# Performance work log

Hardware: AMD Instinct MI355X
Metric: run time of the kernel (lower is better)

Reference implementation:

```python
"""Hybrid interleaved decoder trunk: DEPTH layers, layer i uses token mixer (i mod 4) alone,
sandwiched by a macaron pair of half-step SwiGLU FFNs. Every sub-layer is pre-RMSNorm plus
adaLN shift/scale/gate from a per-sequence conditioning vector c.
  mixer 0: multi-scale causal pooling (PoolFormer style, windows 2/4/8/16 over 4 channel groups)
  mixer 1: forgetting attention (FoX) with QK-norm, swept over 128-query blocks
  mixer 2: S5 complex-diagonal state-space layer (64 groups of 16 channels, 64 complex states each)
  mixer 3: short gated convolution (y = W_out(B * conv3(C * W_in x)))
Inputs: x (BATCH, SEQ, D_MODEL), c (BATCH, D_MODEL) + parameters. Output: (BATCH, SEQ, D_MODEL).
"""
import math
import jax, jax.numpy as jnp
from jax import lax

D_MODEL = 1024
BATCH = 4
SEQ = 8192
DEPTH = 4

N_MIXERS = 4
D_FF = 2816
NORM_EPS = 1e-6
N_SUBLAYERS = 3
N_ADA = 3 * N_SUBLAYERS
POOL_WINDOWS = (2, 4, 8, 16)
POOL_GROUP = D_MODEL // len(POOL_WINDOWS)
POOL_MAX_W = max(POOL_WINDOWS)
FOX_HEADS = 16
FOX_HEAD_DIM = D_MODEL // FOX_HEADS
FOX_BLOCK = 128
S5_GROUP = 16
S5_GROUPS = D_MODEL // S5_GROUP
S5_STATE = 64
S5_DT_MIN = 1e-3
S5_DT_MAX = 1e-1
CONV_WIDTH = 3
LAYERS_PER_MIXER = tuple(len(range(m, DEPTH, N_MIXERS)) for m in range(N_MIXERS))


def rms_norm(x, gain):
    xf = x.astype(jnp.float32)
    y = xf * lax.rsqrt(jnp.mean(xf * xf, axis=-1, keepdims=True) + NORM_EPS)
    return (y * gain.astype(jnp.float32)).astype(x.dtype)


def adaln(x, gain, shift, scale):
    return rms_norm(x, gain) * (1.0 + scale[:, None, :]) + shift[:, None, :]


def swiglu(h, w_in, w_out):
    g, u = jnp.split(h @ w_in, 2, axis=-1)
    return (jax.nn.silu(g) * u) @ w_out


def pool_mixer(h, w_grp, scale):
    """Causal multi-scale pooling: group g -> trailing mean over POOL_WINDOWS[g] positions minus token,
    per-group linear map, per-channel scale. w_grp (4, Cg, Cg), scale (D,)."""
    b_, s_, d_ = h.shape
    hf = h.astype(jnp.float32)
    cs = jnp.cumsum(hf, axis=1)
    cs_pad = jnp.pad(cs, ((0, 0), (POOL_MAX_W, 0), (0, 0)))
    pos = jnp.arange(s_)
    outs = []
    for gi, w in enumerate(POOL_WINDOWS):
        sl = slice(gi * POOL_GROUP, (gi + 1) * POOL_GROUP)
        prev = cs_pad[:, POOL_MAX_W - w:POOL_MAX_W - w + s_, sl]
        cnt = jnp.minimum(pos + 1, w).astype(jnp.float32)[None, :, None]
        outs.append((cs[..., sl] - prev) / cnt - hf[..., sl])
    pooled = jnp.stack(outs, axis=2)
    mixed = jnp.einsum('bsgc,gcd->bsgd', pooled, w_grp.astype(jnp.float32))
    return (mixed.reshape(b_, s_, d_) * scale.astype(jnp.float32)).astype(h.dtype)


def fox_attention(h, w_in, b_f, q_gain, k_gain, w_o):
    """Forgetting attention. w_in (D, 3D+H): single combined q/k/v/forget-gate projection."""
    b_, s_, d_ = h.shape
    proj = h @ w_in
    q, k, v, f_logit = jnp.split(proj, [d_, 2 * d_, 3 * d_], axis=-1)
    q = rms_norm(q.reshape(b_, s_, FOX_HEADS, FOX_HEAD_DIM), q_gain) * (FOX_HEAD_DIM ** -0.5)
    k = rms_norm(k.reshape(b_, s_, FOX_HEADS, FOX_HEAD_DIM), k_gain)
    v = v.reshape(b_, s_, FOX_HEADS, FOX_HEAD_DIM)
    q, k, v = (t.transpose(0, 2, 1, 3) for t in (q, k, v))
    log_f = jax.nn.log_sigmoid((f_logit + b_f).astype(jnp.float32))
    cum_f = jnp.cumsum(log_f, axis=1).transpose(0, 2, 1)
    q_idx = jnp.arange(FOX_BLOCK)
    outs = []
    for blk in range(s_ // FOX_BLOCK):
        q0 = blk * FOX_BLOCK
        kv_end = q0 + FOX_BLOCK
        s = jnp.einsum('bhqd,bhkd->bhqk', q[:, :, q0:kv_end], k[:, :, :kv_end]).astype(jnp.float32)
        s = s + cum_f[:, :, q0:kv_end, None] - cum_f[:, :, None, :kv_end]
        mask = (q0 + q_idx)[:, None] >= jnp.arange(kv_end)[None, :]
        p = jax.nn.softmax(jnp.where(mask, s, -jnp.inf), axis=-1)
        outs.append(jnp.einsum('bhqk,bhkd->bhqd', p.astype(v.dtype), v[:, :, :kv_end]))
    o = jnp.concatenate(outs, axis=2).transpose(0, 2, 1, 3).reshape(b_, s_, d_)
    return o @ w_o


def s5_mixer(h, lam_re, lam_im, log_dt, b_re, b_im, c_re, c_im, d_skip, w_glu):
    """S5: per group g, x_t = Lbar x_{t-1} + Bbar u_t (ZOH), y = Re(C x) + D u, then weighted GLU.
    lam (G,N), log_dt (G,), B (G,N,I), C (G,I,N), d_skip (D,), w_glu (D,D)."""
    f32 = jnp.float32
    b_, s_, d_ = h.shape
    u = h.astype(f32).reshape(b_, s_, S5_GROUPS, S5_GROUP)
    dt = jnp.exp(log_dt.astype(f32))[:, None]
    ar, ai = lam_re.astype(f32), lam_im.astype(f32)
    mag = jnp.exp(ar * dt)
    lb_re, lb_im = mag * jnp.cos(ai * dt), mag * jnp.sin(ai * dt)
    den = ar * ar + ai * ai
    nr, ni = lb_re - 1.0, lb_im
    k_re = (nr * ar + ni * ai) / den
    k_im = (ni * ar - nr * ai) / den
    br, bi = b_re.astype(f32), b_im.astype(f32)
    bb_re = k_re[..., None] * br - k_im[..., None] * bi
    bb_im = k_re[..., None] * bi + k_im[..., None] * br
    x_re = jnp.einsum('bsgi,gni->sbgn', u, bb_re)
    x_im = jnp.einsum('bsgi,gni->sbgn', u, bb_im)
    a_re = jnp.broadcast_to(lb_re, (s_, 1) + lb_re.shape)
    a_im = jnp.broadcast_to(lb_im, (s_, 1) + lb_im.shape)

    def combine(e1, e2):
        a1r, a1i, b1r, b1i = e1
        a2r, a2i, b2r, b2i = e2
        return (a1r * a2r - a1i * a2i, a1r * a2i + a1i * a2r,
                a2r * b1r - a2i * b1i + b2r, a2r * b1i + a2i * b1r + b2i)

    _, _, st_re, st_im = lax.associative_scan(combine, (a_re, a_im, x_re, x_im), axis=0)
    y = (jnp.einsum('sbgn,gin->bsgi', st_re, c_re.astype(f32))
         - jnp.einsum('sbgn,gin->bsgi', st_im, c_im.astype(f32)))
    y = y + d_skip.astype(f32).reshape(S5_GROUPS, S5_GROUP) * u
    g = jax.nn.gelu(y.reshape(b_, s_, d_).astype(h.dtype))
    return g * jax.nn.sigmoid(g @ w_glu)


def short_conv_mixer(h, w_in, conv_w, w_out):
    """y = W_out(B * conv3(C * z)), [B, C, z] = h @ w_in; conv_w (3, 1, D) depthwise causal."""
    b_gate, c_gate, z = jnp.split(h @ w_in, 3, axis=-1)
    conv = lax.conv_general_dilated(c_gate * z, conv_w, window_strides=(1,),
                                    padding=((CONV_WIDTH - 1, 0),),
                                    dimension_numbers=('NWC', 'WIO', 'NWC'),
                                    feature_group_count=D_MODEL)
    return (b_gate * conv) @ w_out


def setup_inputs(seed: int = 0) -> dict:
    key = jax.random.key(seed)
    ks = iter(jax.random.split(key, 32))
    f32 = jnp.float32
    D = D_MODEL
    n_a, n_b, n_c, n_d = LAYERS_PER_MIXER

    def nrm(shape, std):
        return jax.random.normal(next(ks), shape, f32) * std

    x = nrm((BATCH, SEQ, D), 1.0)
    c = nrm((BATCH, D), 1.0)
    ada_w = nrm((DEPTH, D, N_ADA * D), 0.1 * D ** -0.5)
    ada_b = nrm((DEPTH, N_ADA * D), 0.01)
    norm_g = 1.0 + nrm((DEPTH, N_SUBLAYERS, D), 0.01)
    ffn_w_in = nrm((DEPTH, 2, D, 2 * D_FF), D ** -0.5)
    ffn_w_out = nrm((DEPTH, 2, D_FF, D), D_FF ** -0.5)
    pool_w = nrm((n_a, len(POOL_WINDOWS), POOL_GROUP, POOL_GROUP), POOL_GROUP ** -0.5)
    pool_scale = 1.0 + nrm((n_a, D), 0.02)
    fox_w_in = nrm((n_b, D, 3 * D + FOX_HEADS), D ** -0.5)
    fox_b_f = 2.0 + nrm((n_b, FOX_HEADS), 0.5)
    fox_q_gain = 1.0 + nrm((n_b, FOX_HEAD_DIM), 0.01)
    fox_k_gain = 1.0 + nrm((n_b, FOX_HEAD_DIM), 0.01)
    fox_w_o = nrm((n_b, D, D), D ** -0.5)
    n_idx = jnp.arange(S5_STATE, dtype=f32)
    s5_lam_re = -0.5 + nrm((n_c, S5_GROUPS, S5_STATE), 0.01)
    s5_lam_im = math.pi * n_idx + nrm((n_c, S5_GROUPS, S5_STATE), 0.01)
    s5_log_dt = jax.random.uniform(next(ks), (n_c, S5_GROUPS), f32,
                                   math.log(S5_DT_MIN), math.log(S5_DT_MAX))
    s5_b_re = nrm((n_c, S5_GROUPS, S5_STATE, S5_GROUP), (2 * S5_GROUP) ** -0.5)
    s5_b_im = nrm((n_c, S5_GROUPS, S5_STATE, S5_GROUP), (2 * S5_GROUP) ** -0.5)
    s5_c_re = nrm((n_c, S5_GROUPS, S5_GROUP, S5_STATE), 2.0 * S5_STATE ** -0.5)
    s5_c_im = nrm((n_c, S5_GROUPS, S5_GROUP, S5_STATE), 2.0 * S5_STATE ** -0.5)
    s5_d = nrm((n_c, D), 0.5)
    s5_w_glu = nrm((n_c, D, D), D ** -0.5)
    conv_w_in = nrm((n_d, D, 3 * D), D ** -0.5)
    conv_w = nrm((n_d, CONV_WIDTH, 1, D), CONV_WIDTH ** -0.5)
    conv_w_out = nrm((n_d, D, D), D ** -0.5)
    return {"x": x, "c": c, "ada_w": ada_w, "ada_b": ada_b, "norm_g": norm_g,
            "ffn_w_in": ffn_w_in, "ffn_w_out": ffn_w_out,
            "pool_w": pool_w, "pool_scale": pool_scale,
            "fox_w_in": fox_w_in, "fox_b_f": fox_b_f, "fox_q_gain": fox_q_gain,
            "fox_k_gain": fox_k_gain, "fox_w_o": fox_w_o,
            "s5_lam_re": s5_lam_re, "s5_lam_im": s5_lam_im, "s5_log_dt": s5_log_dt,
            "s5_b_re": s5_b_re, "s5_b_im": s5_b_im, "s5_c_re": s5_c_re, "s5_c_im": s5_c_im,
            "s5_d": s5_d, "s5_w_glu": s5_w_glu,
            "conv_w_in": conv_w_in, "conv_w": conv_w, "conv_w_out": conv_w_out}


def reference(x, c, ada_w, ada_b, norm_g, ffn_w_in, ffn_w_out, pool_w, pool_scale,
              fox_w_in, fox_b_f, fox_q_gain, fox_k_gain, fox_w_o,
              s5_lam_re, s5_lam_im, s5_log_dt, s5_b_re, s5_b_im, s5_c_re, s5_c_im,
              s5_d, s5_w_glu, conv_w_in, conv_w, conv_w_out):
    b_ = x.shape[0]
    cond = jax.nn.silu(c)
    for i in range(DEPTH):
        mod = (cond @ ada_w[i] + ada_b[i]).reshape(b_, N_SUBLAYERS, 3, D_MODEL)
        h = adaln(x, norm_g[i, 0], mod[:, 0, 0], mod[:, 0, 1])
        x = x + 0.5 * (1.0 + mod[:, 0, 2][:, None, :]) * swiglu(h, ffn_w_in[i, 0], ffn_w_out[i, 0])
        h = adaln(x, norm_g[i, 1], mod[:, 1, 0], mod[:, 1, 1])
        m, r = i % N_MIXERS, i // N_MIXERS
        if m == 0:
            y = pool_mixer(h, pool_w[r], pool_scale[r])
        elif m == 1:
            y = fox_attention(h, fox_w_in[r], fox_b_f[r], fox_q_gain[r], fox_k_gain[r], fox_w_o[r])
        elif m == 2:
            y = s5_mixer(h, s5_lam_re[r], s5_lam_im[r], s5_log_dt[r], s5_b_re[r], s5_b_im[r],
                         s5_c_re[r], s5_c_im[r], s5_d[r], s5_w_glu[r])
        else:
            y = short_conv_mixer(h, conv_w_in[r], conv_w[r], conv_w_out[r])
        x = x + (1.0 + mod[:, 1, 2][:, None, :]) * y
        h = adaln(x, norm_g[i, 2], mod[:, 2, 0], mod[:, 2, 1])
        x = x + 0.5 * (1.0 + mod[:, 2, 2][:, None, :]) * swiglu(h, ffn_w_in[i, 1], ffn_w_out[i, 1])
    return x
```

## Files before the change

### kernel.hip

```cpp
#include <hip/hip_runtime.h>
#include <hip/hip_cooperative_groups.h>
#include <cstdio>
#include <cstdint>
namespace cg = cooperative_groups;

#ifndef REPMASK
#define REPMASK 0
#endif
#ifndef MK_ONE_LAUNCH
#define MK_ONE_LAUNCH 1
#endif

#define LAS __attribute__((address_space(3)))
typedef unsigned short bf16_t;
typedef short bf16x8 __attribute__((ext_vector_type(8)));
typedef float f32x4 __attribute__((ext_vector_type(4)));
typedef float f32x2 __attribute__((ext_vector_type(2)));
typedef float f32x16 __attribute__((ext_vector_type(16)));
typedef unsigned u32x4 __attribute__((ext_vector_type(4)));
typedef unsigned u32x2 __attribute__((ext_vector_type(2)));
typedef __bf16 bf16x2_t __attribute__((ext_vector_type(2)));
typedef _Float16 h16x4 __attribute__((ext_vector_type(4)));

constexpr int D = 1024, BATCH = 4, SEQ = 8192, M = BATCH * SEQ, DFF = 2816, NMOD = 9 * D;
// ... 259 lines not shown
            asm volatile("" ::: "memory"); }
    }
};

struct EpiQKV {         static constexpr bool HAS_SS = true; static constexpr int NAUX = 2;
    bf16_t *Qo; float* logf; const float *qg, *kg, *bfv; const float* ss; const float* bias; const LAS float* ssl;
    __device__ __forceinline__ const float* aux(int k, const Unit& u, int lane) const {
        return k == 0 ? bias + (size_t)(u.pm >> 5) * NFOX + u.pn * 256 + 4 * lane : (lane < 16 ? qg + 4 * lane : kg + 4 * (lane & 15)); }
    __device__ __forceinline__ void operator()(AccRef acc, const Unit& u, int wr, int wc, int fr, int fq) const {
        const int row0 = u.pm * 256 + wr * 64 + fr;
        float r8[2][4]; load_r8_lds(ssl, wr, fr, fq, r8);
        f32x4 bgv[8];
        { const LAS float* bl = ssl + 4096 + wc * 32 + 8 * fq; const LAS float* gl = ssl + 4096 + 256 + (u.pn < 4 ? 0 : 64) + 8 * fq;
          bgv[0] = *(const LAS f32x4*)bl; bgv[1] = *(const LAS f32x4*)(bl + 4); bgv[2] = *(const LAS f32x4*)(bl + 128); bgv[3] = *(const LAS f32x4*)(bl + 132);
          bgv[4] = *(const LAS f32x4*)gl; bgv[5] = *(const LAS f32x4*)(gl + 4); bgv[6] = *(const LAS f32x4*)(gl + 32); bgv[7] = *(const LAS f32x4*)(gl + 36); }
        if (u.pn < 12) {
            const int which = u.pn >> 2, head = 4 * (u.pn & 3) + wc;
            bf16_t* dst = Qo + (size_t)which * ((WS_R3 - WS_R2) / 2);
            const float gs = which == 0 ? QSCALE : 1.0f;
#pragma unroll
            for (int ai = 0; ai < 2; ++ai)
#pragma unroll
                for (int m = 0; m < 4; ++m) {
                    const int row = row0 + ai * 128 + m * 16; const float r = r8[ai][m];
                    f32x4 v[2][2];
#pragma unroll
                    for (int bj = 0; bj < 2; ++bj)
#pragma unroll
                        for (int n = 0; n < 2; ++n) v[bj][n] = acc[ai][bj][m][n] * r + bgv[bj * 2 + n];
                    float rinv = 1.0f;
                    if (which < 2) { float sq = 0.f;
#pragma unroll
                        for (int bj = 0; bj < 2; ++bj)
#pragma unroll
                            for (int n = 0; n < 2; ++n) { const f32x4 a = v[bj][n]; sq += (a[0] * a[0] + a[1] * a[1]) + (a[2] * a[2] + a[3] * a[3]); }
                        sq += __shfl_xor(sq, 16); sq += __shfl_xor(sq, 32);
                        rinv = rsqrtf(sq * (1.0f / 64.0f) + EPS) * gs; }
                    bf16_t* rp = dst + (size_t)row * D + head * 64 + 8 * fq;
#pragma unroll
                    for (int bj = 0; bj < 2; ++bj) {
                        f32x4 g0 = {1.f, 1.f, 1.f, 1.f}, g1 = g0;
                        if (which < 2) { g0 = bgv[4 + bj * 2]; g1 = bgv[5 + bj * 2]; }
                        *(u32x4*)(rp + 32 * bj) = pack8(v[bj][0] * rinv * g0, v[bj][1] * rinv * g1); }
                    asm volatile("" ::: "memory");
                }
        } else if (wc == 0 && fq < 2) {
#pragma unroll
            for (int ai = 0; ai < 2; ++ai)
#pragma unroll
                for (int m = 0; m < 4; ++m) { const int row = row0 + ai * 128 + m * 16; const float r = r8[ai][m];
#pragma unroll
                    for (int n = 0; n < 2; ++n) { const f32x4 bb = *(const f32x4*)(bfv + 8 * fq + 4 * n) + bgv[n]; f32x4 v = acc[ai][0][m][n] * r + bb;
#pragma unroll
                        for (int j = 0; j < 4; ++j) v[j] = log_sigmoid(v[j]);
                        *(f32x4*)(logf + (size_t)row * 16 + 8 * fq + 4 * n) = v; } }
        }
    }
};

struct EpiConvIn {      static constexpr bool HAS_SS = true; static constexpr int NAUX = 1;
    bf16_t *CZ, *BG; const float* ss; const float* bias; const LAS float* ssl;
    __device__ __forceinline__ const float* aux(int, const Unit& u, int lane) const { return bias + (size_t)(u.pm >> 5) * (3 * D) + u.pn * 256 + 4 * lane; }
    __device__ __forceinline__ void operator()(AccRef acc, const Unit& u, int wr, int wc, int fr, int fq) const {
        const int row0 = u.pm * 256 + wr * 64 + fr;
        const LAS float* bl = ssl + 4096 + wc * 32 + 8 * fq;
        const f32x4 bv[2][2] = {{*(const LAS f32x4*)bl, *(const LAS f32x4*)(bl + 4)}, {*(const LAS f32x4*)(bl + 128), *(const LAS f32x4*)(bl + 132)}};
        float r8[2][4]; load_r8_lds(ssl, wr, fr, fq, r8);
        if (u.pn < 8) {
#pragma unroll
            for (int ai = 0; ai < 2; ++ai)
#pragma unroll
                for (int m = 0; m < 4; ++m) { const int row = row0 + ai * 128 + m * 16; const float r = r8[ai][m];
                    *(u32x4*)(CZ + (size_t)row * D + u.pn * 128 + wc * 32 + 8 * fq) = pack8((acc[ai][0][m][0] * r + bv[0][0]) * (acc[ai][1][m][0] * r + bv[1][0]), (acc[ai][0][m][1] * r + bv[0][1]) * (acc[ai][1][m][1] * r + bv[1][1])); }
        } else {
#pragma unroll
            for (int ai = 0; ai < 2; ++ai)
#pragma unroll
                for (int m = 0; m < 4; ++m) { const int row = row0 + ai * 128 + m * 16; const float r = r8[ai][m];
#pragma unroll
                    for (int bj = 0; bj < 2; ++bj)
                        *(u32x4*)(BG + (size_t)row * D + (u.pn - 8) * 256 + bj * 128 + wc * 32 + 8 * fq) = pack8(acc[ai][bj][m][0] * r + bv[bj][0], acc[ai][bj][m][1] * r + bv[bj][1]); }
        }
    }
};

__device__ __forceinline__ int colmap(int type, int r) {
    const int pn = r >> 8, c = r & 255;
    if (type == 1) return (c >> 7) * DFF + pn * 128 + (c & 127);
    if (type == 2) return r < 3072 ? pn * 256 + ((c >> 5) & 3) * 64 + (c >> 7) * 32 + (c & 31) : r;
    if (type == 3) return pn < 8 ? 1024 + (c >> 7) * 1024 + pn * 128 + (c & 127) : (pn - 8) * 256 + c;
    return r;
}
__device__ __forceinline__ void transpose_item(const float* W, int ld, int K, bf16_t* WT, int type, int nvalid, LAS float* scr, int kb, int nb, int lane) {
    const int k0 = 64 * kb, n0 = 32 * nb; const int sc = colmap(type, n0) + (lane & 31); const bool ok = sc < nvalid;
    float wv[32];
#pragma unroll
    for (int i = 0; i < 32; ++i) { const int kk = 2 * i + (lane >> 5); wv[i] = ok ? W[(size_t)(k0 + kk) * ld + sc] : 0.f; }
#pragma unroll
    for (int i = 0; i < 32; ++i) { const int kk = 2 * i + (lane >> 5); scr[kk * 33 + (lane & 31)] = wv[i]; }
    asm volatile("s_waitcnt lgkmcnt(0)" ::: "memory");
    const int c = lane & 7;
#pragma unroll
    for (int j = 0; j < 4; ++j) { const int n = (lane >> 3) + 8 * j; const LAS float* s = scr + (8 * c) * 33 + n;
        u32x4 o; o.x = pk_bf16(s[0 * 33], s[1 * 33]); o.y = pk_bf16(s[2 * 33], s[3 * 33]); o.z = pk_bf16(s[4 * 33], s[5 * 33]); o.w = pk_bf16(s[6 * 33], s[7 * 33]);
        *(u32x4*)(WT + (size_t)(n0 + n) * K + k0 + 8 * c) = o; }
    asm volatile("s_waitcnt lgkmcnt(0)" ::: "memory");
}

// ... 187 lines not shown
        for (int i = 0; i < 16; ++i) biasK[base + (size_t)i * 16] = -LOG2E * (v[i] + off);
        __syncthreads();
    }
}

__device__ __forceinline__ int crow(int r, int hi) { return (r & 3) + 8 * (r >> 2) + 4 * hi; }
__device__ __forceinline__ void att_tile(const LAS unsigned char* bb, const bf16x8 (&qr)[4], int t, int wq0, int qloc, int r32, int hi, float& mrun, float& lrun, f32x16 (&oT)[2]) {
    constexpr int ROWB = 144, KT = 64 * ROWB;
    const LAS float* bias = (const LAS float*)(bb + 2 * KT);
    f32x16 p0, p1;
#pragma unroll
    for (int g4 = 0; g4 < 4; ++g4) { const f32x4 b0 = *(const LAS f32x4*)(bias + 8 * g4 + 4 * hi), b1 = *(const LAS f32x4*)(bias + 32 + 8 * g4 + 4 * hi);
#pragma unroll
        for (int j = 0; j < 4; ++j) { p0[4 * g4 + j] = b0[j]; p1[4 * g4 + j] = b1[j]; } }
#pragma unroll
    for (int d0 = 0; d0 < 4; ++d0) {
        const bf16x8 k0 = *(const LAS bf16x8*)(bb + r32 * ROWB + d0 * 32 + hi * 16);
        const bf16x8 k1 = *(const LAS bf16x8*)(bb + (32 + r32) * ROWB + d0 * 32 + hi * 16);
        p0 = __builtin_amdgcn_mfma_f32_32x32x16_bf16(k0, qr[d0], p0, 0, 0, 0);
        p1 = __builtin_amdgcn_mfma_f32_32x32x16_bf16(k1, qr[d0], p1, 0, 0, 0);
    }
    if (64 * t + 63 > wq0) {
#pragma unroll
        for (int r = 0; r < 16; ++r) { const int kv = 64 * t + crow(r, hi); if (kv > qloc) p0[r] = -1e30f; if (kv + 32 > qloc) p1[r] = -1e30f; }
    }
    float mt = fmaxf(p0[0], p1[0]);
#pragma unroll
    for (int r = 1; r < 16; ++r) mt = fmaxf(mt, fmaxf(p0[r], p1[r]));
    mt = fmaxf(mt, __shfl_xor(mt, 32));
    const float mnew = fmaxf(mrun, mt);
    const float alpha = __builtin_amdgcn_exp2f(mrun - mnew);
    mrun = mnew;
    float ls = 0.f;
#pragma unroll
    for (int r = 0; r < 16; ++r) { p0[r] = __builtin_amdgcn_exp2f(p0[r] - mnew); p1[r] = __builtin_amdgcn_exp2f(p1[r] - mnew); ls += p0[r] + p1[r]; }
    lrun = lrun * alpha + ls;
#pragma unroll
    for (int r = 0; r < 16; ++r) { oT[0][r] *= alpha; oT[1][r] *= alpha; }
    bf16x8 pf[4];
    { u32x4 w;
      w.x = pk_bf16(p0[0], p0[1]); w.y = pk_bf16(p0[2], p0[3]); w.z = pk_bf16(p0[4], p0[5]); w.w = pk_bf16(p0[6], p0[7]); pf[0] = __builtin_bit_cast(bf16x8, w);
      w.x = pk_bf16(p0[8], p0[9]); w.y = pk_bf16(p0[10], p0[11]); w.z = pk_bf16(p0[12], p0[13]); w.w = pk_bf16(p0[14], p0[15]); pf[1] = __builtin_bit_cast(bf16x8, w);
      w.x = pk_bf16(p1[0], p1[1]); w.y = pk_bf16(p1[2], p1[3]); w.z = pk_bf16(p1[4], p1[5]); w.w = pk_bf16(p1[6], p1[7]); pf[2] = __builtin_bit_cast(bf16x8, w);
      w.x = pk_bf16(p1[8], p1[9]); w.y = pk_bf16(p1[10], p1[11]); w.z = pk_bf16(p1[12], p1[13]); w.w = pk_bf16(p1[14], p1[15]); pf[3] = __builtin_bit_cast(bf16x8, w); }
    const LAS unsigned char* vt = bb + KT;
#pragma unroll
    for (int db = 0; db < 2; ++db)
#pragma unroll
        for (int cc = 0; cc < 4; ++cc) {
            const bf16x8 vf = *(const LAS bf16x8*)(vt + (32 * db + r32) * ROWB + cc * 32 + hi * 16);
            oT[db] = __builtin_amdgcn_mfma_f32_32x32x16_bf16(vf, pf[cc], oT[db], 0, 0, 0);
        }
}
__device__ __forceinline__ void attn_phase(LAS unsigned char* lds, const bf16_t* Q, const bf16_t* Kg, const bf16_t* Vg, bf16_t* O, const float* biasK, const float* qg, const float* kg) {
    const int tid = opaque_tid(), lane = tid & 63, wid = __builtin_amdgcn_readfirstlane(tid >> 6), r32 = lane & 31, hi = lane >> 5;
    const int G = gridDim.x, c = blockIdx.x;
    constexpr int ROWB = 144, KT = 64 * ROWB, BUF = 2 * KT + 256;
    const int kvr = tid >> 3, ch = tid & 7;
    const int slot = (kvr & ~15) | (kvr & 3) | ((kvr & 4) << 1) | ((kvr & 8) >> 1);
    float SB; { float a = fabsf(qg[lane]), b2 = fabsf(kg[lane]);
#pragma unroll
        for (int o = 1; o < 64; o <<= 1) { a = fmaxf(a, __shfl_xor(a, o)); b2 = fmaxf(b2, __shfl_xor(b2, o)); }
        SB = 64.0f * a * b2 * QSCALE * 1.02f; }
    for (int i = 0; i * G < 1024; ++i) {
        const int pidx = i * G + ((i & 1) ? (G - 1 - c) : c);
        if (pidx >= 1024) continue;
        const int qb = 15 - (pidx >> 6), bh = ((pidx & 63) + 9 * (pidx >> 8)) & 63, b = bh >> 4, h = bh & 15;
        const int q0 = qb * 512, NT = 8 * qb + 8;
        const size_t rowbase = (size_t)b * SEQ;
        bf16x8 qr[2][4];
#pragma unroll
        for (int sb = 0; sb < 2; ++sb)
#pragma unroll
            for (int d0 = 0; d0 < 4; ++d0) qr[sb][d0] = *(const bf16x8*)(Q + (rowbase + q0 + 256 * sb + wid * 32 + r32) * D + h * 64 + d0 * 16 + hi * 8);
        const float ref = biasK[(rowbase + q0 + 511) * 16 + h];
        const bf16_t* kp = Kg + (rowbase + kvr) * D + h * 64 + ch * 8;
        const bf16_t* vp = Vg + (rowbase + kvr) * D + h * 64 + ch * 8;
        const float* bp = biasK + (rowbase + (tid & 63)) * 16 + h;
        u32x4 kreg = *(const u32x4*)(kp + (size_t)(NT - 1) * 64 * D), vreg = *(const u32x4*)(vp + (size_t)(NT - 1) * 64 * D); float breg = (tid < 64) ? bp[(size_t)(NT - 1) * 64 * 16] - ref : 0.f;
#define ATT_WRITE(bufi) do { LAS unsigned char* bb_ = lds + (bufi) * BUF; \
            *(LAS u32x4*)(bb_ + kvr * ROWB + ch * 16) = kreg; \
            LAS bf16_t* vt_ = (LAS bf16_t*)(bb_ + KT) + (ch * 8) * (ROWB / 2) + slot; \
            vt_[0 * (ROWB / 2)] = (bf16_t)(vreg.x & 0xffff); vt_[1 * (ROWB / 2)] = (bf16_t)(vreg.x >> 16); \
            vt_[2 * (ROWB / 2)] = (bf16_t)(vreg.y & 0xffff); vt_[3 * (ROWB / 2)] = (bf16_t)(vreg.y >> 16); \
            vt_[4 * (ROWB / 2)] = (bf16_t)(vreg.z & 0xffff); vt_[5 * (ROWB / 2)] = (bf16_t)(vreg.z >> 16); \
            vt_[6 * (ROWB / 2)] = (bf16_t)(vreg.w & 0xffff); vt_[7 * (ROWB / 2)] = (bf16_t)(vreg.w >> 16); \
            if (tid < 64) ((LAS float*)(bb_ + 2 * KT))[tid] = breg; } while (0)
        ATT_WRITE((NT - 1) & 1);
        __syncthreads();
        float mrun[2] = {-1e30f, -1e30f}, lrun[2] = {0.f, 0.f};
        f32x16 oT[2][2];
#pragma unroll
        for (int r = 0; r < 16; ++r) { oT[0][0][r] = 0.f; oT[0][1][r] = 0.f; oT[1][0][r] = 0.f; oT[1][1][r] = 0.f; }
        for (int t = NT - 1; t >= 0; --t) {
            const int cur = t & 1;
            if (t > 0) { kreg = *(const u32x4*)(kp + (size_t)(t - 1) * 64 * D); vreg = *(const u32x4*)(vp + (size_t)(t - 1) * 64 * D); if (tid < 64) breg = bp[(size_t)(t - 1) * 64 * 16] - ref; }
            const LAS unsigned char* bb = lds + cur * BUF;
            const float bmax = ((const LAS float*)(bb + 2 * KT))[63];
            int dead = 1;
#pragma unroll
            for (int sb = 0; sb < 2; ++sb) {
                const int wq0 = q0 + 256 * sb + wid * 32;
                const int dsb = __all((SB + bmax - mrun[sb]) < -150.0f);
                if (64 * t <= wq0 + 31) {
                    if (!dsb) att_tile(bb, qr[sb], t, wq0, wq0 + r32, r32, hi, mrun[sb], lrun[sb], oT[sb]);
                    dead &= dsb;
                } else dead = 0;
            }
            if (t > 0) ATT_WRITE(cur ^ 1);
            { LAS int* fl = (LAS int*)(lds + 2 * BUF) + cur * 8;
              if (lane == 0) fl[wid] = dead;
              __syncthreads();
              const LAS u32x4* fv = (const LAS u32x4*)fl; const u32x4 f0 = fv[0], f1 = fv[1];
              if ((f0.x & f0.y & f0.z & f0.w & f1.x & f1.y & f1.z & f1.w) != 0u) break; }
        }
#undef ATT_WRITE
#pragma unroll
        for (int sb = 0; sb < 2; ++sb) {
            const float ltot = lrun[sb] + __shfl_xor(lrun[sb], 32);
            const float rl = 1.0f / ltot;
            bf16_t* op = O + (rowbase + q0 + 256 * sb + wid * 32 + r32) * D + h * 64;
#pragma unroll
            for (int db = 0; db < 2; ++db)
#pragma unroll
                for (int g4 = 0; g4 < 4; ++g4) { u32x2 w; w.x = pk_bf16(oT[sb][db][4 * g4] * rl, oT[sb][db][4 * g4 + 1] * rl); w.y = pk_bf16(oT[sb][db][4 * g4 + 2] * rl, oT[sb][db][4 * g4 + 3] * rl);
                    *(u32x2*)(op + 32 * db + 8 * g4 + 4 * hi) = w; }
        }
    }
}

template <bool PASS_B>
__device__ __forceinline__ void s5_phase(KP kp, LAS unsigned char* lds, const bf16_t* hb, const float* ss, const float* shiftl, f32x2* Ebuf, bf16_t* gout) {
    const int tid = opaque_tid(), lane = tid & 63, wid = __builtin_amdgcn_readfirstlane(tid >> 6), l31 = lane & 31, hi = lane >> 5;
    constexpr int XROW = 272;
    LAS unsigned char* xS = lds + wid * (32 * XROW);
    const float *lam_re = kp->in[14], *lam_im = kp->in[15], *log_dt = kp->in[16], *b_re = kp->in[17], *b_im = kp->in[18], *c_re = kp->in[19], *c_im = kp->in[20], *d_skip = kp->in[21];
    const int gw = blockIdx.x * NWAVES + wid, NGW = gridDim.x * NWAVES;
    const int arow = 128 * ((l31 >> 2) & 1) + (l31 & 3) + 4 * (l31 >> 3);
    int gprev = -1;
    float lbr[2] = {0.f, 0.f}, lbi[2] = {0.f, 0.f}, p128r[2] = {0.f, 0.f}, p128i[2] = {0.f, 0.f}; bf16x8 bbf[4]; bf16x8 cf[8], df[2];
    for (int it = gw; it < 8192; it += NGW) {
        const int g = it & 63, b = (it >> 6) & 3, cp = it >> 8, ck = 2 * cp + hi;
        const size_t rowA = (size_t)b * SEQ + cp * 256;
        const float* shp = shiftl + (size_t)b * NMOD + 16 * g + 8 * hi; const f32x4 sh0 = *(const f32x4*)shp, sh1 = *(const f32x4*)(shp + 4);
        u32x4 uraw; f32x4 sp[4];
#define S5_ULOAD(blk_) do { const size_t row_ = rowA + arow + 16 * (blk_); uraw = *(const u32x4*)(hb + row_ * D + 16 * g + 8 * hi); \
            _Pragma("unroll") for (int pn_ = 0; pn_ < 4; ++pn_) sp[pn_] = *(const f32x4*)(ss + ((size_t)pn_ * M + row_) * 4); } while (0)
#define S5_UPACK(dst_) do { float t_ = 0.f; _Pragma("unroll") for (int pn_ = 0; pn_ < 4; ++pn_) t_ += (sp[pn_][0] + sp[pn_][1]) + (sp[pn_][2] + sp[pn_][3]); const float r_ = rs_of(t_); \
            dst_ = __builtin_bit_cast(bf16x8, pack8((f32x4){bf_lo(uraw.x), bf_hi(uraw.x), bf_lo(uraw.y), bf_hi(uraw.y)} * r_ + sh0, (f32x4){bf_lo(uraw.z), bf_hi(uraw.z), bf_lo(uraw.w), bf_hi(uraw.w)} * r_ + sh1)); } while (0)
// ... 31 lines not shown
                if (ks >= 4) { a = -a; bq = -bq; }
                if (!cv) { a = (f32x4){0.f, 0.f, 0.f, 0.f}; bq = a; }
                cf[ks] = __builtin_bit_cast(bf16x8, pack8(a, bq));
            }
            { const float dv = d_skip[16 * g + ci]; const unsigned dh = pk_bf16(dv, 0.f) & 0xffffu; const float dl = dv - bf_lo(dh); const unsigned dlo = pk_bf16(dl, 0.f) & 0xffffu;
              bf16x8 z = {0, 0, 0, 0, 0, 0, 0, 0}; df[0] = z; df[1] = z;
              const int j = ci - 8 * hi;
#pragma unroll
              for (int jj = 0; jj < 8; ++jj) if (cv && jj == j) { df[0][jj] = (short)dh; df[1][jj] = (short)dlo; } }
        }
        }
        float xr[2] = {0.f, 0.f}, xi[2] = {0.f, 0.f};
        if (PASS_B) {
            const f32x2* Ep0 = Ebuf + (((size_t)b * 64 + g) * 64) * 64 + l31;
            const int ckmax = 2 * cp + 1;
            for (int cb0 = 0; cb0 < ckmax; cb0 += 4) {
                f32x2 e0[4], e1[4];
#pragma unroll
                for (int k = 0; k < 4; ++k) { const int c2 = (cb0 + k < ckmax) ? cb0 + k : ckmax - 1; e0[k] = Ep0[(size_t)c2 * 64]; e1[k] = Ep0[(size_t)c2 * 64 + 32]; }
#pragma unroll
                for (int k = 0; k < 4; ++k) if (cb0 + k < ck) {
                    float t = p128r[0] * xr[0] - p128i[0] * xi[0] + e0[k].x; xi[0] = p128r[0] * xi[0] + p128i[0] * xr[0] + e0[k].y; xr[0] = t;
                    t = p128r[1] * xr[1] - p128i[1] * xi[1] + e1[k].x; xi[1] = p128r[1] * xi[1] + p128i[1] * xr[1] + e1[k].y; xr[1] = t; }
            }
        }
        bf16x8 uf; S5_UPACK(uf);
#pragma unroll 1
        for (int blk = 0; blk < 8; ++blk) {
            if (blk < 7) S5_ULOAD(blk + 1);
            f32x16 bu[4];
            { f32x16 z;
#pragma unroll
              for (int r = 0; r < 16; ++r) z[r] = 0.f;
#pragma unroll
              for (int cb = 0; cb < 4; ++cb) bu[cb] = __builtin_amdgcn_mfma_f32_32x32x16_bf16(uf, bbf[cb], z, 0, 0, 0); }
#pragma unroll
            for (int r = 0; r < 16; ++r) {
#pragma unroll
                for (int s2 = 0; s2 < 2; ++s2) { const float t2 = lbr[s2] * xr[s2] - lbi[s2] * xi[s2] + bu[s2][r]; xi[s2] = lbr[s2] * xi[s2] + lbi[s2] * xr[s2] + bu[2 + s2][r]; xr[s2] = t2;
                    bu[s2][r] = xr[s2]; bu[2 + s2][r] = xi[s2]; }
            }
            if (PASS_B) {
#pragma unroll
                for (int r = 0; r < 16; ++r) { LAS bf16_t* xp = (LAS bf16_t*)(xS + crow(r, hi) * XROW) + l31;
#pragma unroll
                    for (int cb = 0; cb < 4; ++cb) xp[32 * cb] = (bf16_t)(pk_bf16(bu[cb][r], 0.f) & 0xffffu); }
                f32x16 y;
#pragma unroll
                for (int r = 0; r < 16; ++r) y[r] = 0.f;
                y = __builtin_amdgcn_mfma_f32_32x32x16_bf16(uf, df[0], y, 0, 0, 0);
                y = __builtin_amdgcn_mfma_f32_32x32x16_bf16(uf, df[1], y, 0, 0, 0);
#pragma unroll
                for (int ks = 0; ks < 8; ++ks) { const bf16x8 af = *(const LAS bf16x8*)(xS + l31 * XROW + (16 * ks + 8 * hi) * 2); y = __builtin_amdgcn_mfma_f32_32x32x16_bf16(af, cf[ks], y, 0, 0, 0); }
                {
                    const int roff = (l31 < 16) ? 0 : 8;
#pragma unroll
                    for (int k = 0; k < 8; ++k) {
                        const auto sw = __builtin_amdgcn_permlane16_swap(__float_as_uint(y[k]), __float_as_uint(y[8 + k]), false, false);
                        gout[(rowA + 128 * hi + 16 * blk + roff + k) * D + 16 * g + (l31 & 15)] = (bf16_t)(pk_bf16(gelu_tanh(__uint_as_float(sw[0])), 0.f) & 0xffffu); }
                }
            }
            if (blk < 7) S5_UPACK(uf);
        }
#undef S5_ULOAD
#undef S5_UPACK
        if (!PASS_B) {
#pragma unroll
            for (int s2 = 0; s2 < 2; ++s2) Ebuf[((((size_t)b * 64 + g) * 64) + ck) * 64 + l31 + 32 * s2] = (f32x2){xr[s2], xi[s2]};
        }
    }
}

#define XB_TMO      128
#define XB_XCNT(j)  (256  + 64 * (j))
#define XB_XSUB(j)  (1280 + 64 * (j))
#define XB_XGEN(j)  (2304 + 64 * (j))
#define XB_TOP      3328
#define XB_TOPGEN   3392
#define XCD_BAR_WORDS 3456
#define XB_SPIN_CAP (1u << 18)

__device__ __forceinline__ unsigned xb_ld(unsigned* p)              { return __hip_atomic_load(p, __ATOMIC_RELAXED, __HIP_MEMORY_SCOPE_AGENT); }
__device__ __forceinline__ unsigned xb_add(unsigned* p, unsigned v) { return __hip_atomic_fetch_add(p, v, __ATOMIC_RELAXED, __HIP_MEMORY_SCOPE_AGENT); }
__device__ __forceinline__ unsigned xb_xcc_id() { return (unsigned)__builtin_amdgcn_s_getreg((3 << 11) | 20) & 0xFu; }
#define XB_SPIN(cond, bar) do { unsigned _sp = 0; while (cond) { __builtin_amdgcn_s_sleep(1); \
    if ((++_sp & 255u) == 0u) { if (xb_ld(&(bar)[XB_TMO])) break; if (_sp > XB_SPIN_CAP) { atomicAdd(&(bar)[XB_TMO], 1u); break; } } } } while (0)

struct XcdBarrier {
    unsigned* bar; unsigned x;
    volatile LAS unsigned* st;
};

__device__ __forceinline__ XcdBarrier xcd_barrier_post(unsigned* bar, volatile LAS unsigned* st) {
    XcdBarrier b; b.bar = bar; b.x = xb_xcc_id(); b.st = st;
    if (threadIdx.x == 0) (void)xb_add(&bar[XB_XCNT(b.x)], 1u);
    return b;
}
__device__ __forceinline__ void xcd_barrier_complete(unsigned* bar, unsigned x, unsigned& nloc, unsigned& nx) {
    const unsigned G = gridDim.x * gridDim.y * gridDim.z;
    unsigned sum, cnt, mine, sp = 0u;
    for (;;) {
        sum = 0u; cnt = 0u; mine = 0u;
#pragma unroll
        for (unsigned j = 0; j < 16; ++j) { const unsigned c = xb_ld(&bar[XB_XCNT(j)]); sum += c; cnt += (c > 0u) ? 1u : 0u; mine = (j == x) ? c : mine; }
        if (sum == G) break;
        __builtin_amdgcn_s_sleep(1);
        if ((++sp & 255u) == 0u) { if (xb_ld(&bar[XB_TMO])) break; if (sp > XB_SPIN_CAP) { atomicAdd(&bar[XB_TMO], 1u); break; } }
    }
    nloc = mine > 0u ? mine : 1u; nx = cnt > 0u ? cnt : 1u;
}

__device__ __forceinline__ void xcd_barrier(const XcdBarrier& b) {
    asm volatile("s_waitcnt vmcnt(0)" ::: "memory");
    __syncthreads();
    if (threadIdx.x == 0) {
        unsigned* bar = b.bar;
        __builtin_amdgcn_s_waitcnt(0);
        unsigned nloc = b.st[0], nx = b.st[1];
        if (nloc == 0u) { xcd_barrier_complete(bar, b.x, nloc, nx); b.st[0] = nloc; b.st[1] = nx; }
        const unsigned old = xb_add(&bar[XB_XSUB(b.x)], 1u);
        const unsigned gen = old / nloc;
        if (old + 1u == (gen + 1u) * nloc) {
            __builtin_amdgcn_fence(__ATOMIC_RELEASE, "agent");
            asm volatile("s_waitcnt vmcnt(0)" ::: "memory");
            const unsigned og = xb_add(&bar[XB_TOP], 1u);
            const unsigned tg = og / nx;
            if (og + 1u == (tg + 1u) * nx) xb_add(&bar[XB_TOPGEN], 1u);
            else XB_SPIN(xb_ld(&bar[XB_TOPGEN]) == tg, bar);
            __builtin_amdgcn_fence(__ATOMIC_ACQUIRE, "agent");
            xb_add(&bar[XB_XGEN(b.x)], 1u);
            asm volatile("s_waitcnt vmcnt(0)" ::: "memory");
        } else {
            XB_SPIN(xb_ld(&bar[XB_XGEN(b.x)]) == gen, bar);
            __builtin_amdgcn_fence(__ATOMIC_ACQUIRE, "agent");
            asm volatile("s_waitcnt vmcnt(0)" ::: "memory");
        }
    }
    __syncthreads();
}


enum Kind { K_PROLOGUE, K_NORM, K_FFNIN, K_FFNOUT, K_POOL_EW, K_POOL_GEMM, K_QKV, K_CUMSUM, K_ATTN, K_WO, K_S5A, K_S5B, K_GLU, K_CONVIN, K_CONV_EW, K_CONVOUT };
constexpr int NPHASES = 2 + 6 + 8 + 7 + 7;
__host__ __device__ inline void decode_phase(int ph, int& layer, int& kind, int& sub) {
    layer = 0; sub = 0; kind = K_PROLOGUE; if (ph == 0) return;
    if (ph == 1) { kind = K_NORM; return; }
    int r = ph - 2;
    for (int l = 0; l < 4; ++l) {
        const int nm = (l == 0) ? 2 : (l == 1 ? 4 : 3), n = 4 + nm;
        if (r < n) { layer = l;
            if (r < 2) { sub = 0; kind = r == 0 ? K_FFNIN : K_FFNOUT; }
            else if (r < 2 + nm) { sub = 1; const int q = r - 2;
                kind = l == 0 ? (q == 0 ? K_POOL_EW : K_POOL_GEMM) : l == 1 ? (q == 0 ? K_QKV : q == 1 ? K_CUMSUM : q == 2 ? K_ATTN : K_WO)
                     : l == 2 ? (q == 0 ? K_S5A : q == 1 ? K_S5B : K_GLU) : (q == 0 ? K_CONVIN : q == 1 ? K_CONV_EW : K_CONVOUT); }
            else { sub = 2; const int q = r - 2 - nm; kind = q == 0 ? K_FFNIN : K_FFNOUT; }
            return; }
        r -= n;
    }
}

__global__ void __launch_bounds__(NTHREADS, 2) mega_fwd(Params p_arg) {
    extern __shared__ __attribute__((aligned(16))) unsigned char lds_raw[];
    LAS unsigned char* lds = (LAS unsigned char*)lds_raw;
    cg::grid_group grid = cg::this_grid();
    const KP kp0 = (KP)__builtin_amdgcn_kernarg_segment_ptr();
    const int lo = kp0->lo, hi = kp0->hi;
    volatile LAS unsigned* bst = (volatile LAS unsigned*)(lds + LDS_MAIN + LDS_SSL);
    if (threadIdx.x < 4) bst[threadIdx.x] = 0u;
    __syncthreads();
    const XcdBarrier xbar = xcd_barrier_post((unsigned*)(kp0->ws + WS_BAR), bst);
#define WSP(T, off) ((T*)(ws + (off)))
    for (int ph = lo; ph < hi; ++ph) {
        KP kp = kp0; asm volatile("" : "+s"(kp));
        int layer, kind, sub; decode_phase(ph, layer, kind, sub);
        const int reps = 1 + ((REPMASK >> kind) & 1);
        for (int rep = 0; rep < reps; ++rep) {
        if (rep) xcd_barrier(xbar);
        unsigned char* ws = kp->ws;
        const int sidx = layer * 3 + sub;
        switch (kind) {
        case K_PROLOGUE: prologue_phase(kp, lds, rep); break;
        case K_NORM: norm0_phase(kp); break;
        case K_FFNIN: {
            const int ffi = layer * 2 + (sub == 2 ? 1 : 0);
            const pg8::Gemm g{WSP(const bf16_t, WS_HB), WSP(const bf16_t, WS_WFFIN) + (size_t)ffi * 2 * DFF * D, M, 2 * DFF, D, D, 0};
            pg8::StaticOrder S; S.init(M, 2 * DFF, gridDim.x, blockIdx.x);
            const EpiSwiglu E{WSP(bf16_t, WS_HH), WSP(const float, WS_SS) + (size_t)(sidx & 1) * 16 * M, WSP(const float, WS_BIASV) + (size_t)ffi * BV_FFN, (const LAS float*)(lds + LDS_MAIN)};
            pg8::gemm_phase<EpiSwiglu, true>(lds, g, S, E);
        } break;
        case K_QKV: {
            const pg8::Gemm g{WSP(const bf16_t, WS_HB), WSP(const bf16_t, WS_WFOXIN), M, NFOX, D, D, 0};
            pg8::StaticOrder S; S.init(M, NFOX, gridDim.x, blockIdx.x);
            const EpiQKV E{WSP(bf16_t, WS_R2), WSP(float, WS_LOGF), kp->in[11], kp->in[12], kp->in[10], WSP(const float, WS_SS) + (size_t)(sidx & 1) * 16 * M, WSP(const float, WS_BIASV) + BV_QKV_OFF, (const LAS float*)(lds + LDS_MAIN)};
            pg8::gemm_phase<EpiQKV, true>(lds, g, S, E);
        } break;
        case K_CONVIN: {
            const pg8::Gemm g{WSP(const bf16_t, WS_HB), WSP(const bf16_t, WS_WCONVIN), M, 3 * D, D, D, 0};
            pg8::StaticOrder S; S.init(M, 3 * D, gridDim.x, blockIdx.x);
            const EpiConvIn E{WSP(bf16_t, WS_R2), WSP(bf16_t, WS_R3), WSP(const float, WS_SS) + (size_t)(sidx & 1) * 16 * M, WSP(const float, WS_BIASV) + BV_CONV_OFF, (const LAS float*)(lds + LDS_MAIN)};
            pg8::gemm_phase<EpiConvIn, true>(lds, g, S, E);
        } break;
        case K_FFNOUT: case K_POOL_GEMM: case K_WO: case K_GLU: case K_CONVOUT: {
            const int ffi = layer * 2 + (sub == 2 ? 1 : 0);
            size_t aoff = WS_R2, boff; int K = D, lda = D, apn = 0; float coef = 1.0f; const float* colscale = nullptr; const bf16_t* glu = nullptr;
            if (kind == K_FFNOUT) { aoff = WS_HH; boff = WS_WFFOUT + (size_t)ffi * D * DFF * 2; K = DFF; lda = DFF; coef = 0.5f; }
            else if (kind == K_POOL_GEMM) { boff = WS_WPOOL; K = 256; apn = 256; colscale = kp->in[8]; }
            else if (kind == K_WO) { aoff = WS_HH; boff = WS_WFOXO; }
            else if (kind == K_GLU) { boff = WS_WGLU; glu = WSP(const bf16_t, WS_R2); }
            else { aoff = WS_R4; boff = WS_WCONVOUT; }
            const pg8::Gemm g{WSP(const bf16_t, aoff), WSP(const bf16_t, boff), M, D, K, lda, apn};
            pg8::StaticOrder S; S.init(M, D, gridDim.x, blockIdx.x);
            if (kind == K_GLU) {
                const EpiRes<true> E{WSP(const _Float16, WS_XH), nullptr, WSP(_Float16, WS_XH), WSP(const float, WS_MOD) + (size_t)layer * 4 * NMOD + (sub * 3 + 2) * D, colscale, glu,
                                     WSP(const float, WS_GS) + (size_t)(sidx + 1) * 4 * D, WSP(float, WS_SS) + (size_t)((sidx + 1) & 1) * 16 * M, WSP(bf16_t, WS_HB), (rep + 1 < reps) ? 0.0f : coef, 0};
                pg8::gemm_phase<EpiRes<true>, true>(lds, g, S, E);
            } else {
                const EpiRes<false> E{WSP(const _Float16, WS_XH), sidx == 11 ? kp->out : nullptr, WSP(_Float16, WS_XH), WSP(const float, WS_MOD) + (size_t)layer * 4 * NMOD + (sub * 3 + 2) * D, colscale, glu,
                                      sidx < 11 ? WSP(const float, WS_GS) + (size_t)(sidx + 1) * 4 * D : nullptr, WSP(float, WS_SS) + (size_t)((sidx + 1) & 1) * 16 * M, WSP(bf16_t, WS_HB), (rep + 1 < reps) ? 0.0f : coef, 0};
                pg8::gemm_phase<EpiRes<false>, true>(lds, g, S, E);
            }
        } break;
        case K_POOL_EW: pool_phase(WSP(const bf16_t, WS_HB), WSP(const float, WS_SS) + (size_t)(sidx & 1) * 16 * M, WSP(const float, WS_MOD) + (size_t)layer * 4 * NMOD + 3 * D, WSP(bf16_t, WS_R2)); break;
        case K_CUMSUM: cumsum_phase(WSP(const float, WS_LOGF), WSP(float, WS_BIASK), lds); break;
        case K_ATTN: attn_phase(lds, WSP(const bf16_t, WS_R2), WSP(const bf16_t, WS_R3), WSP(const bf16_t, WS_R4), WSP(bf16_t, WS_HH), WSP(const float, WS_BIASK), kp->in[11], kp->in[12]); break;
        case K_S5A: s5_phase<false>(kp, lds, WSP(const bf16_t, WS_HB), WSP(const float, WS_SS) + (size_t)(sidx & 1) * 16 * M, WSP(const float, WS_MOD) + (size_t)layer * 4 * NMOD + 3 * D, WSP(f32x2, WS_E), WSP(bf16_t, WS_R2)); break;
        case K_S5B: s5_phase<true>(kp, lds, WSP(const bf16_t, WS_HB), WSP(const float, WS_SS) + (size_t)(sidx & 1) * 16 * M, WSP(const float, WS_MOD) + (size_t)layer * 4 * NMOD + 3 * D, WSP(f32x2, WS_E), WSP(bf16_t, WS_R2)); break;
        case K_CONV_EW: conv_phase(WSP(const bf16_t, WS_R2), WSP(const bf16_t, WS_R3), kp->in[24], WSP(bf16_t, WS_R4)); break;
        default: break;
        }
        }
        if (ph + 1 < hi) { if (ph == lo) grid.sync(); else xcd_barrier(xbar); }
    }
#undef WSP
}

extern "C" void kernel_launch(void* const* d_in, const int* in_sizes, int n_in, void* d_out, int out_size, void* d_ws, size_t ws_size, hipStream_t stream) {
    static int grid = 0;
    if (grid == 0) {
        if (n_in != 26 || out_size != M * D || ws_size < WS_END) { fprintf(stderr, "kernel_launch: unexpected shapes (n_in %d out %d ws %zu)\n", n_in, out_size, ws_size); grid = -1; return; }
        int dev = 0, cus = 0, per_cu = 0;
        (void)hipGetDevice(&dev); (void)hipDeviceGetAttribute(&cus, hipDeviceAttributeMultiprocessorCount, dev);
        if (hipFuncSetAttribute((const void*)mega_fwd, hipFuncAttributeMaxDynamicSharedMemorySize, LDS_BYTES) != hipSuccess) { fprintf(stderr, "kernel_launch: hipFuncSetAttribute failed\n"); grid = -1; return; }
        if (hipOccupancyMaxActiveBlocksPerMultiprocessor(&per_cu, (const void*)mega_fwd, NTHREADS, LDS_BYTES) != hipSuccess || per_cu < 1) { fprintf(stderr, "kernel_launch: occupancy query gave %d\n", per_cu); per_cu = 1; }
        (void)hipGetLastError();
        grid = cus * per_cu;
        fprintf(stderr, "kernel_launch: grid %d (cus %d x %d)\n", grid, cus, per_cu);
    }
    if (grid < 0) return;
    (void)hipMemsetAsync((unsigned char*)d_ws + WS_BAR, 0, BAR_BYTES, stream);
    Params p{};
    for (int i = 0; i < 26; ++i) p.in[i] = (const float*)d_in[i];
    p.out = (float*)d_out; p.ws = (unsigned char*)d_ws;
#if MK_ONE_LAUNCH
    p.lo = 0; p.hi = NPHASES;
    void* args[] = {&p};
    hipError_t e = hipLaunchCooperativeKernel((const void*)mega_fwd, dim3(grid), dim3(NTHREADS), args, LDS_BYTES, stream);
    if (e != hipSuccess) fprintf(stderr, "cooperative launch failed: %s (grid %d)\n", hipGetErrorString(e), grid);
#else
    for (int ph = 0; ph < NPHASES; ++ph) {
        p.lo = ph; p.hi = ph + 1;
        hipLaunchKernelGGL(mega_fwd, dim3(grid), dim3(NTHREADS), LDS_BYTES, stream, p);
    }
#endif
}
```

Baseline: 5.961 ms.

## Fuse FoX forget-gate cumsum into attention phase, transpose logf layout

The separate cumsum phase (and its grid-wide barrier) is removed. Each attention work item now computes the prefix sum of log-forget values for its (batch, head) over the full sequence in LDS, which requires logf to be stored transposed as [b][h][seq]. The QKV epilogue now writes log-sigmoid values as scattered scalars instead of f32x4 vectors. This trades one phase and one barrier for redundant per-tile scans (one per query block per head) and uncoalesced logf stores. An unrelated S5 output change replaces the permlane16 swap with half-lane writes of 16 rows each.

```diff
diff --git a/kernel.hip b/kernel.hip
--- a/kernel.hip
+++ b/kernel.hip
@@ -335,8 +335,7 @@
 #pragma unroll
                     for (int n = 0; n < 2; ++n) { const f32x4 bb = *(const f32x4*)(bfv + 8 * fq + 4 * n) + bgv[n]; f32x4 v = acc[ai][0][m][n] * r + bb;
 #pragma unroll
-                        for (int j = 0; j < 4; ++j) v[j] = log_sigmoid(v[j]);
-                        *(f32x4*)(logf + (size_t)row * 16 + 8 * fq + 4 * n) = v; } }
+                        for (int j = 0; j < 4; ++j) logf[((size_t)(row >> 13) * 16 + 8 * fq + 4 * n + j) * SEQ + (row & (SEQ - 1))] = log_sigmoid(v[j]); } }
         }
     }
 };
@@ -630,7 +629,7 @@
             oT[db] = __builtin_amdgcn_mfma_f32_32x32x16_bf16(vf, pf[cc], oT[db], 0, 0, 0);
         }
 }
-__device__ __forceinline__ void attn_phase(LAS unsigned char* lds, const bf16_t* Q, const bf16_t* Kg, const bf16_t* Vg, bf16_t* O, const float* biasK, const float* qg, const float* kg) {
+__device__ __forceinline__ void attn_phase(LAS unsigned char* lds, const bf16_t* Q, const bf16_t* Kg, const bf16_t* Vg, bf16_t* O, const float* logf, const float* qg, const float* kg) {
     const int tid = opaque_tid(), lane = tid & 63, wid = __builtin_amdgcn_readfirstlane(tid >> 6), r32 = lane & 31, hi = lane >> 5;
     const int G = gridDim.x, c = blockIdx.x;
     constexpr int ROWB = 144, KT = 64 * ROWB, BUF = 2 * KT + 256;
@@ -651,11 +650,27 @@
         for (int sb = 0; sb < 2; ++sb)
 #pragma unroll
             for (int d0 = 0; d0 < 4; ++d0) qr[sb][d0] = *(const bf16x8*)(Q + (rowbase + q0 + 256 * sb + wid * 32 + r32) * D + h * 64 + d0 * 16 + hi * 8);
-        const float ref = biasK[(rowbase + q0 + 511) * 16 + h];
+        LAS float* wt = (LAS float*)(lds + 2 * BUF + 64); LAS float* bL = (LAS float*)(lds + 2 * BUF + 128);
+        { const f32x4* lf = (const f32x4*)(logf + ((size_t)b * 16 + h) * SEQ + tid * 16);
+          const f32x4 l0 = lf[0], l1 = lf[1], l2 = lf[2], l3 = lf[3];
+          float v[16] = {l0[0], l0[1], l0[2], l0[3], l1[0], l1[1], l1[2], l1[3], l2[0], l2[1], l2[2], l2[3], l3[0], l3[1], l3[2], l3[3]};
+#pragma unroll
+          for (int e = 1; e < 16; ++e) v[e] += v[e - 1];
+          float inc = v[15];
+#pragma unroll
+          for (int o = 1; o < 64; o <<= 1) { const float tt = __shfl_up(inc, o); if (lane >= o) inc += tt; }
+          if (lane == 63) wt[wid] = inc;
+          __syncthreads();
+          float off = inc - v[15];
+          for (int w2 = 0; w2 < wid; ++w2) off += wt[w2];
+#pragma unroll
+          for (int e = 0; e < 16; ++e) bL[tid * 16 + e] = -LOG2E * (v[e] + off);
+          __syncthreads(); }
+        const float ref = bL[q0 + 511];
         const bf16_t* kp = Kg + (rowbase + kvr) * D + h * 64 + ch * 8;
         const bf16_t* vp = Vg + (rowbase + kvr) * D + h * 64 + ch * 8;
-        const float* bp = biasK + (rowbase + (tid & 63)) * 16 + h;
-        u32x4 kreg = *(const u32x4*)(kp + (size_t)(NT - 1) * 64 * D), vreg = *(const u32x4*)(vp + (size_t)(NT - 1) * 64 * D); float breg = (tid < 64) ? bp[(size_t)(NT - 1) * 64 * 16] - ref : 0.f;
+        const LAS float* bp = bL + (tid & 63);
+        u32x4 kreg = *(const u32x4*)(kp + (size_t)(NT - 1) * 64 * D), vreg = *(const u32x4*)(vp + (size_t)(NT - 1) * 64 * D); float breg = (tid < 64) ? bp[(NT - 1) * 64] - ref : 0.f;
 #define ATT_WRITE(bufi) do { LAS unsigned char* bb_ = lds + (bufi) * BUF; \
             *(LAS u32x4*)(bb_ + kvr * ROWB + ch * 16) = kreg; \
             LAS bf16_t* vt_ = (LAS bf16_t*)(bb_ + KT) + (ch * 8) * (ROWB / 2) + slot; \
@@ -672,7 +687,7 @@
         for (int r = 0; r < 16; ++r) { oT[0][0][r] = 0.f; oT[0][1][r] = 0.f; oT[1][0][r] = 0.f; oT[1][1][r] = 0.f; }
         for (int t = NT - 1; t >= 0; --t) {
             const int cur = t & 1;
-            if (t > 0) { kreg = *(const u32x4*)(kp + (size_t)(t - 1) * 64 * D); vreg = *(const u32x4*)(vp + (size_t)(t - 1) * 64 * D); if (tid < 64) breg = bp[(size_t)(t - 1) * 64 * 16] - ref; }
+            if (t > 0) { kreg = *(const u32x4*)(kp + (size_t)(t - 1) * 64 * D); vreg = *(const u32x4*)(vp + (size_t)(t - 1) * 64 * D); if (tid < 64) breg = bp[(t - 1) * 64] - ref; }
             const LAS unsigned char* bb = lds + cur * BUF;
             const float bmax = ((const LAS float*)(bb + 2 * KT))[63];
             int dead = 1;
@@ -810,12 +825,9 @@
                 y = __builtin_amdgcn_mfma_f32_32x32x16_bf16(uf, df[1], y, 0, 0, 0);
 #pragma unroll
                 for (int ks = 0; ks < 8; ++ks) { const bf16x8 af = *(const LAS bf16x8*)(xS + l31 * XROW + (16 * ks + 8 * hi) * 2); y = __builtin_amdgcn_mfma_f32_32x32x16_bf16(af, cf[ks], y, 0, 0, 0); }
-                {
-                    const int roff = (l31 < 16) ? 0 : 8;
-#pragma unroll
-                    for (int k = 0; k < 8; ++k) {
-                        const auto sw = __builtin_amdgcn_permlane16_swap(__float_as_uint(y[k]), __float_as_uint(y[8 + k]), false, false);
-                        gout[(rowA + 128 * hi + 16 * blk + roff + k) * D + 16 * g + (l31 & 15)] = (bf16_t)(pk_bf16(gelu_tanh(__uint_as_float(sw[0])), 0.f) & 0xffffu); }
+                if (l31 < 16) {
+#pragma unroll
+                    for (int r = 0; r < 16; ++r) gout[(rowA + 128 * hi + 16 * blk + r) * D + 16 * g + l31] = (bf16_t)(pk_bf16(gelu_tanh(y[r]), 0.f) & 0xffffu);
                 }
             }
             if (blk < 7) S5_UPACK(uf);
@@ -899,17 +911,17 @@
 
 
 enum Kind { K_PROLOGUE, K_NORM, K_FFNIN, K_FFNOUT, K_POOL_EW, K_POOL_GEMM, K_QKV, K_CUMSUM, K_ATTN, K_WO, K_S5A, K_S5B, K_GLU, K_CONVIN, K_CONV_EW, K_CONVOUT };
-constexpr int NPHASES = 2 + 6 + 8 + 7 + 7;
+constexpr int NPHASES = 2 + 6 + 7 + 7 + 7;
 __host__ __device__ inline void decode_phase(int ph, int& layer, int& kind, int& sub) {
     layer = 0; sub = 0; kind = K_PROLOGUE; if (ph == 0) return;
     if (ph == 1) { kind = K_NORM; return; }
     int r = ph - 2;
     for (int l = 0; l < 4; ++l) {
-        const int nm = (l == 0) ? 2 : (l == 1 ? 4 : 3), n = 4 + nm;
+        const int nm = (l == 0) ? 2 : 3, n = 4 + nm;
         if (r < n) { layer = l;
             if (r < 2) { sub = 0; kind = r == 0 ? K_FFNIN : K_FFNOUT; }
             else if (r < 2 + nm) { sub = 1; const int q = r - 2;
-                kind = l == 0 ? (q == 0 ? K_POOL_EW : K_POOL_GEMM) : l == 1 ? (q == 0 ? K_QKV : q == 1 ? K_CUMSUM : q == 2 ? K_ATTN : K_WO)
+                kind = l == 0 ? (q == 0 ? K_POOL_EW : K_POOL_GEMM) : l == 1 ? (q == 0 ? K_QKV : q == 1 ? K_ATTN : K_WO)
                      : l == 2 ? (q == 0 ? K_S5A : q == 1 ? K_S5B : K_GLU) : (q == 0 ? K_CONVIN : q == 1 ? K_CONV_EW : K_CONVOUT); }
             else { sub = 2; const int q = r - 2 - nm; kind = q == 0 ? K_FFNIN : K_FFNOUT; }
             return; }
@@ -980,7 +992,7 @@
         } break;
         case K_POOL_EW: pool_phase(WSP(const bf16_t, WS_HB), WSP(const float, WS_SS) + (size_t)(sidx & 1) * 16 * M, WSP(const float, WS_MOD) + (size_t)layer * 4 * NMOD + 3 * D, WSP(bf16_t, WS_R2)); break;
         case K_CUMSUM: cumsum_phase(WSP(const float, WS_LOGF), WSP(float, WS_BIASK), lds); break;
-        case K_ATTN: attn_phase(lds, WSP(const bf16_t, WS_R2), WSP(const bf16_t, WS_R3), WSP(const bf16_t, WS_R4), WSP(bf16_t, WS_HH), WSP(const float, WS_BIASK), kp->in[11], kp->in[12]); break;
+        case K_ATTN: attn_phase(lds, WSP(const bf16_t, WS_R2), WSP(const bf16_t, WS_R3), WSP(const bf16_t, WS_R4), WSP(bf16_t, WS_HH), WSP(const float, WS_LOGF), kp->in[11], kp->in[12]); break;
         case K_S5A: s5_phase<false>(kp, lds, WSP(const bf16_t, WS_HB), WSP(const float, WS_SS) + (size_t)(sidx & 1) * 16 * M, WSP(const float, WS_MOD) + (size_t)layer * 4 * NMOD + 3 * D, WSP(f32x2, WS_E), WSP(bf16_t, WS_R2)); break;
         case K_S5B: s5_phase<true>(kp, lds, WSP(const bf16_t, WS_HB), WSP(const float, WS_SS) + (size_t)(sidx & 1) * 16 * M, WSP(const float, WS_MOD) + (size_t)layer * 4 * NMOD + 3 * D, WSP(f32x2, WS_E), WSP(bf16_t, WS_R2)); break;
         case K_CONV_EW: conv_phase(WSP(const bf16_t, WS_R2), WSP(const bf16_t, WS_R3), kp->in[24], WSP(bf16_t, WS_R4)); break;
```

After: 5.939 ms (median of 2 runs). About the same (-0.4%).
